# Performance work log

Hardware: AMD Instinct MI355X
Metric: run time of the kernel (lower is better)

The kernel has to match this reference:

```python
"""Hybrid bidirectional encoder block (Griffin-style gated parallel merge).

One trunk layer:
  h      = RMSNorm(x)
  proj   = h @ W_in  (single combined projection; columns partitioned into
           [ssm z | ssm xBC | ssm dt_fwd | ssm dt_bwd | attn q | attn k | attn v | gate_ssm | gate_attn])
  A-branch: Mamba-2 SSD, centred depthwise conv on x/B/C, forward + backward chunked scans
            with separate dt-bias / A per direction, summed, D skip, SiLU(z) gate, grouped RMSNorm,
            up-projection to D_MODEL
  B-branch: GQA with per-head RMS-normalised q/k, 2-D axial rotary over the (row, col) token grid,
            bidirectional softmax swept over 128-query blocks, up-projection to D_MODEL
  x      = x + W_out( sigmoid(g_ssm) * A + sigmoid(g_attn) * B )
  x      = x + W2( relu(RMSNorm(x) @ W1)^2 )
  out    = RMSNorm_final(x)
Inputs: x (BATCH, SEQ, D_MODEL) float32 plus per-layer weights stacked on a leading DEPTH axis.
Output: (BATCH, SEQ, D_MODEL).
"""
import jax, jax.numpy as jnp
from jax import lax
import numpy as np

D_MODEL = 2048
BATCH = 4
SEQ = 4096
DEPTH = 1

EPS = 1e-6
SSM_D_INNER = 2048
SSM_HEAD_DIM = 64
SSM_HEADS = SSM_D_INNER // SSM_HEAD_DIM
SSM_GROUPS = 8
SSM_STATE = 128
SSM_CONV_K = 5
SSM_CHUNK = 128
SSM_XBC = SSM_D_INNER + 2 * SSM_GROUPS * SSM_STATE
ATTN_HEAD_DIM = 128
ATTN_Q_HEADS = 16
ATTN_KV_HEADS = 4
ATTN_Q_BLOCK = 128
ROPE_THETA = 10000.0
GRID_W = 64
D_FF = 4 * D_MODEL
IN_SIZES = (SSM_D_INNER, SSM_XBC, SSM_HEADS, SSM_HEADS,
            ATTN_Q_HEADS * ATTN_HEAD_DIM, ATTN_KV_HEADS * ATTN_HEAD_DIM, ATTN_KV_HEADS * ATTN_HEAD_DIM,
            D_MODEL, D_MODEL)
N_IN = sum(IN_SIZES)


def rms_norm(x, g):
    xf = x.astype(jnp.float32)
    y = xf * lax.rsqrt(jnp.mean(xf * xf, axis=-1, keepdims=True) + EPS)
    return (y * g.astype(jnp.float32)).astype(x.dtype)


def split_points(sizes):
    pts, acc = [], 0
    for s in sizes[:-1]:
        acc += s
        pts.append(acc)
    return pts


def centred_depthwise_conv(u, w, b):
    c = u.shape[-1]
    k = w.shape[0]
    out = lax.conv_general_dilated(
        u, w.reshape(k, 1, c).astype(u.dtype), window_strides=(1,),
        padding=[(k // 2, k // 2)], dimension_numbers=("NWC", "WIO", "NWC"),
        feature_group_count=c)
    return out + b.astype(u.dtype)


def ssd_scan(xh, a, bg, cg, chunk):
    """Chunked SSD scan (one direction).
    xh (b,s,h,p) = x*dt ; a (b,s,h) = dt*A (<=0) ; bg, cg (b,s,g,n). Returns (b,s,h,p)."""
    b, s, h, p = xh.shape
    g, n = bg.shape[-2:]
    r = h // g
    c = s // chunk
    x = xh.reshape(b, c, chunk, g, r, p)
    a = a.reshape(b, c, chunk, g, r)
    bm = bg.reshape(b, c, chunk, g, n)
    cm = cg.reshape(b, c, chunk, g, n)
    a_cum = jnp.cumsum(a, axis=2)
    seg = a_cum[:, :, :, None] - a_cum[:, :, None, :]
    mask = jnp.tril(jnp.ones((chunk, chunk), dtype=bool))[:, :, None, None]
    decay = jnp.exp(jnp.where(mask, seg, -jnp.inf))
    scores = jnp.einsum('bclgn,bcsgn->bclsg', cm, bm)
    y_diag = jnp.einsum('bclsg,bclsgr,bcsgrp->bclgrp', scores, decay, x)
    decay_to_end = jnp.exp(a_cum[:, :, -1:] - a_cum)
    chunk_states = jnp.einsum('bclgn,bclgr,bclgrp->bcgrpn', bm, decay_to_end, x)
    chunk_decay = jnp.exp(a_cum[:, :, -1])

    def step(state, inp):
        st, dec = inp
        return state * dec[..., None, None] + st, state

    init = jnp.zeros((b, g, r, p, n), chunk_states.dtype)
    _, states_in = lax.scan(step, init, (jnp.moveaxis(chunk_states, 1, 0), jnp.moveaxis(chunk_decay, 1, 0)))
    states_in = jnp.moveaxis(states_in, 0, 1)
    y_off = jnp.einsum('bclgn,bcgrpn,bclgr->bclgrp', cm, states_in, jnp.exp(a_cum))
    return (y_diag + y_off).reshape(b, s, h, p)


def mamba2_bidir(z, xbc, dt_f, dt_b, conv_w, conv_b, dt_bias_f, dt_bias_b, a_log_f, a_log_b, d_skip, norm_g):
    b, s, _ = z.shape
    xbc = jax.nn.silu(centred_depthwise_conv(xbc, conv_w, conv_b))
    xs, bm, cm = jnp.split(xbc, [SSM_D_INNER, SSM_D_INNER + SSM_GROUPS * SSM_STATE], axis=-1)
    xs = xs.reshape(b, s, SSM_HEADS, SSM_HEAD_DIM)
    bm = bm.reshape(b, s, SSM_GROUPS, SSM_STATE)
    cm = cm.reshape(b, s, SSM_GROUPS, SSM_STATE)

    def direction(xs_d, bm_d, cm_d, dt_raw, dt_bias, a_log):
        dt = jax.nn.softplus(dt_raw.astype(jnp.float32) + dt_bias.astype(jnp.float32))
        a = -jnp.exp(a_log.astype(jnp.float32)) * dt
        return ssd_scan(xs_d * dt[..., None], a, bm_d, cm_d, SSM_CHUNK)

    flip = lambda t: jnp.flip(t, axis=1)
    y_f = direction(xs, bm, cm, dt_f, dt_bias_f, a_log_f)
    y_b = flip(direction(flip(xs), flip(bm), flip(cm), flip(dt_b), dt_bias_b, a_log_b))
    y = y_f + y_b + d_skip.astype(jnp.float32)[:, None] * xs
    y = y.reshape(b, s, SSM_D_INNER) * jax.nn.silu(z.astype(jnp.float32))
    y = rms_norm(y.reshape(b, s, SSM_GROUPS, SSM_D_INNER // SSM_GROUPS),
                 norm_g.reshape(SSM_GROUPS, SSM_D_INNER // SSM_GROUPS))
    return y.reshape(b, s, SSM_D_INNER).astype(z.dtype)


def axial_rope_tables(seq):
    rows = seq // GRID_W
    row = jnp.repeat(jnp.arange(rows, dtype=jnp.float32), GRID_W)
    col = jnp.tile(jnp.arange(GRID_W, dtype=jnp.float32), rows)
    half = ATTN_HEAD_DIM // 2
    inv_freq = 1.0 / (ROPE_THETA ** (jnp.arange(0, half, 2, dtype=jnp.float32) / half))
    ang = jnp.concatenate([row[:, None] * inv_freq, col[:, None] * inv_freq], axis=-1)
    return jnp.cos(ang), jnp.sin(ang)


def apply_rope(x, cos, sin):
    b, s, h, d = x.shape
    xf = x.astype(jnp.float32).reshape(b, s, h, d // 2, 2)
    x0, x1 = xf[..., 0], xf[..., 1]
    c = cos[None, :, None, :]
    sn = sin[None, :, None, :]
    out = jnp.stack([x0 * c - x1 * sn, x0 * sn + x1 * c], axis=-1)
    return out.reshape(b, s, h, d).astype(x.dtype)


def gqa_bidir_blocks(q, k, v):
    b, s, hq, d = q.shape
    hkv = k.shape[2]
    r = hq // hkv
    nblk = s // ATTN_Q_BLOCK
    scale = d ** -0.5
    qb = (q * scale).reshape(b, nblk, ATTN_Q_BLOCK, hkv, r, d).transpose(1, 0, 2, 3, 4, 5)

    def one_block(qblk):
        sc = jnp.einsum('blkrd,bskd->bkrls', qblk, k).astype(jnp.float32)
        prob = jax.nn.softmax(sc, axis=-1).astype(v.dtype)
        return jnp.einsum('bkrls,bskd->blkrd', prob, v)

    out = lax.map(one_block, qb)
    return out.transpose(1, 0, 2, 3, 4, 5).reshape(b, s, hq * d)


def setup_inputs(seed: int = 0) -> dict:
    key = jax.random.key(seed)
    ks = jax.random.split(key, 24)
    f32 = jnp.float32
    nrm = lambda k, shape, scale: jax.random.normal(k, shape, f32) * scale
    gain = lambda k, shape: 1.0 + 0.02 * jax.random.normal(k, shape, f32)
    L = DEPTH
    dt_lo, dt_hi = 1e-3, 1e-1

    def dt_bias(k):
        u = jax.random.uniform(k, (L, SSM_HEADS), f32)
        dt = jnp.exp(u * (np.log(dt_hi) - np.log(dt_lo)) + np.log(dt_lo))
        return dt + jnp.log(-jnp.expm1(-dt))

    def a_log(k):
        return jnp.log(jax.random.uniform(k, (L, SSM_HEADS), f32, 1.0, 16.0))

    return {
        "x": jax.random.normal(ks[0], (BATCH, SEQ, D_MODEL), f32),
        "g_mix": gain(ks[1], (L, D_MODEL)),
        "w_in": nrm(ks[2], (L, D_MODEL, N_IN), D_MODEL ** -0.5),
        "conv_w": nrm(ks[3], (L, SSM_CONV_K, SSM_XBC), SSM_CONV_K ** -0.5),
        "conv_b": nrm(ks[4], (L, SSM_XBC), 0.02),
        "dt_bias_f": dt_bias(ks[5]),
        "dt_bias_b": dt_bias(ks[6]),
        "a_log_f": a_log(ks[7]),
        "a_log_b": a_log(ks[8]),
        "d_skip": gain(ks[9], (L, SSM_HEADS)),
        "ssm_norm_g": gain(ks[10], (L, SSM_D_INNER)),
        "q_norm_g": gain(ks[11], (L, ATTN_HEAD_DIM)),
        "k_norm_g": gain(ks[12], (L, ATTN_HEAD_DIM)),
        "w_ssm_up": nrm(ks[13], (L, SSM_D_INNER, D_MODEL), SSM_D_INNER ** -0.5),
        "w_attn_up": nrm(ks[14], (L, ATTN_Q_HEADS * ATTN_HEAD_DIM, D_MODEL), (ATTN_Q_HEADS * ATTN_HEAD_DIM) ** -0.5),
        "w_out": nrm(ks[15], (L, D_MODEL, D_MODEL), D_MODEL ** -0.5),
        "g_mlp": gain(ks[16], (L, D_MODEL)),
        "w_mlp_in": nrm(ks[17], (L, D_MODEL, D_FF), D_MODEL ** -0.5),
        "w_mlp_out": nrm(ks[18], (L, D_FF, D_MODEL), D_FF ** -0.5),
        "g_final": gain(ks[19], (D_MODEL,)),
    }


def reference(x, g_mix, w_in, conv_w, conv_b, dt_bias_f, dt_bias_b, a_log_f, a_log_b, d_skip,
              ssm_norm_g, q_norm_g, k_norm_g, w_ssm_up, w_attn_up, w_out, g_mlp, w_mlp_in,
              w_mlp_out, g_final):
    b, s, _ = x.shape
    cos, sin = axial_rope_tables(s)
    for layer in range(DEPTH):
        h = rms_norm(x, g_mix[layer])
        proj = h @ w_in[layer]
        z, xbc, dt_f, dt_b, q, k, v, gate_a, gate_b = jnp.split(proj, split_points(IN_SIZES), axis=-1)

        y_ssm = mamba2_bidir(z, xbc, dt_f, dt_b, conv_w[layer], conv_b[layer],
                             dt_bias_f[layer], dt_bias_b[layer], a_log_f[layer], a_log_b[layer],
                             d_skip[layer], ssm_norm_g[layer])

        q = rms_norm(q.reshape(b, s, ATTN_Q_HEADS, ATTN_HEAD_DIM), q_norm_g[layer])
        k = rms_norm(k.reshape(b, s, ATTN_KV_HEADS, ATTN_HEAD_DIM), k_norm_g[layer])
        v = v.reshape(b, s, ATTN_KV_HEADS, ATTN_HEAD_DIM)
        q = apply_rope(q, cos, sin)
        k = apply_rope(k, cos, sin)
        y_attn = gqa_bidir_blocks(q, k, v)

        branch_a = y_ssm @ w_ssm_up[layer]
        branch_b = y_attn @ w_attn_up[layer]
        merged = jax.nn.sigmoid(gate_a) * branch_a + jax.nn.sigmoid(gate_b) * branch_b
        x = x + merged @ w_out[layer]
        h2 = rms_norm(x, g_mlp[layer])
        x = x + jnp.square(jax.nn.relu(h2 @ w_mlp_in[layer])) @ w_mlp_out[layer]
    return rms_norm(x, g_final)
```

## Files before the change

### kernel.hip

```cpp
#include <hip/hip_runtime.h>
#include <hip/hip_bf16.h>
#include <hip/hip_cooperative_groups.h>
#include <cstdio>
#include <cstdint>
namespace cg = cooperative_groups;

typedef unsigned short u16;
typedef short s16x4v __attribute__((ext_vector_type(4)));
typedef float f32x2v __attribute__((ext_vector_type(2)));
typedef unsigned u32x2v __attribute__((ext_vector_type(2)));
#define LAS3 __attribute__((address_space(3)))

constexpr int T_TOK = 16384, SEQ = 4096, DM = 2048, DFF = 8192, NIN = 13376;
constexpr int NPROJ_PAD = 13312;
constexpr float EPSN = 1e-6f;
constexpr size_t MiB = 1024 * 1024;
constexpr size_t WS_R0 = 0;
constexpr size_t WS_Z = 128 * MiB;
constexpr size_t WS_Q = 192 * MiB;
constexpr size_t WS_K = 256 * MiB;
constexpr size_t WS_V = 272 * MiB;
constexpr size_t WS_GA = 288 * MiB;
constexpr size_t WS_GB = 320 * MiB;
constexpr size_t WS_MG = 352 * MiB;
constexpr size_t WS_U = 128 * MiB;
constexpr size_t WS_WSSM = 416 * MiB;
constexpr size_t WS_WATT = 424 * MiB;
constexpr size_t WS_WOUT = 432 * MiB;
constexpr size_t WS_W2T = 440 * MiB;
constexpr size_t WS_DT = 472 * MiB;
constexpr size_t WS_ROPE = 476 * MiB;
constexpr size_t WS_CDEC = WS_ROPE + 64 * 1024;
constexpr size_t WS_BAR = WS_ROPE + 128 * 1024;
constexpr size_t WS_PCNT = WS_ROPE + 144 * 1024;
constexpr size_t BAR_ZERO_BYTES = 48 * 1024;
constexpr size_t WS_SSQ1 = 477 * MiB;
constexpr size_t WS_SSQ2 = WS_SSQ1;
constexpr size_t WS_W1T = 479 * MiB;
constexpr size_t WS_END = 511 * MiB;
constexpr size_t WS_DUMP = WS_ROPE + 256 * 1024;
constexpr size_t DO_H = 0, DO_WIN = 64 * MiB, DO_XBC = 0, DO_X1B = 0, DO_W1T = 64 * MiB;

constexpr int LDS_BYTES = 148 * 1024;

struct Params {
    const float* x; const float* g_mix; const float* w_in; const float* conv_w; const float* conv_b;
    const float* dt_bias_f; const float* dt_bias_b; const float* a_log_f; const float* a_log_b; const float* d_skip;
    const float* ssm_norm_g; const float* q_norm_g; const float* k_norm_g; const float* w_ssm_up; const float* w_attn_up;
    const float* w_out; const float* g_mlp; const float* w_mlp_in; const float* w_mlp_out; const float* g_final;
    float* out; unsigned char* ws; __hip_bfloat16* aq; const __hip_bfloat16* ak; const __hip_bfloat16* av; int seq; int pad;
};

__device__ __forceinline__ float bf2f(u16 v) { return __uint_as_float(((unsigned)v) << 16); }
__device__ __forceinline__ unsigned cvtpk2(float lo, float hi) { unsigned r; asm volatile("v_cvt_pk_bf16_f32 %0, %1, %2" : "=v"(r) : "v"(lo), "v"(hi)); return r; }
__device__ __forceinline__ u16 f2bf(float x) { return (u16)(cvtpk2(x, 0.f) & 0xffffu); }
__device__ __forceinline__ float lo_bf(unsigned w) { return __uint_as_float(w << 16); }
__device__ __forceinline__ float hi_bf(unsigned w) { return __uint_as_float(w & 0xffff0000u); }
__device__ __forceinline__ float sigmoidf_(float x) { return __builtin_amdgcn_rcpf(1.f + __expf(-x)); }
__device__ __forceinline__ float siluf_(float x) { return x * __builtin_amdgcn_rcpf(1.f + __expf(-x)); }

__device__ __forceinline__ int opaque_tid() { int t = threadIdx.x; asm volatile("" : "+v"(t)); return t; }

namespace pg8 {
#define PG8_LAS __attribute__((address_space(3)))
typedef unsigned short bf16_t;
typedef short bf16x8 __attribute__((ext_vector_type(8)));
typedef float f32x4 __attribute__((ext_vector_type(4)));
typedef unsigned u32x4 __attribute__((ext_vector_type(4)));
constexpr int BM = 256, BK = 64, HALF = 128, HTB = HALF * BK * 2  , STAGE_BYTES = 8 * HTB, NXCD = 8, WGM = 8;

__host__ __device__ __forceinline__ int lds_byte(int r, int c) { const int st = (r >> 4) * 2 + (c >> 5), rr = r & 15, cc = c & 31, ob = rr * 64 + cc * 2; return st * 1024 + (ob ^ (((ob >> 9) & 1) << 5)); }
__host__ __device__ __forceinline__ void stage_rc(int b, int& R, int& C) { const int st = b / 1024, sb = b % 1024, swz = sb ^ (((sb >> 9) & 1) << 5); R = (st >> 1) * 16 + swz / 64; C = (st & 1) * 32 + (swz % 64) / 2; }
__host__ __device__ __forceinline__ int perm32(int rho) { const int n = rho >> 4, i = rho & 15; return 8 * (i >> 2) + 4 * n + (i & 3); }

struct Unit { int pm, pn; };
struct Gemm { const bf16_t* A; const bf16_t* Bt; int M, N, K; const bf16_t* A2; const bf16_t* Bt2; };

struct StaticOrder {
    int nM, nN, nwg, G, c;
    __host__ __device__ void init(int M, int N, int G_, int c_) { nM = M / BM; nN = N / BM; nwg = nM * nN; G = G_; c = c_; }
    __host__ __device__ bool next(int i, Unit& u) const {
        const long L = (long)i * G + c; if (L >= nwg) return false;
        int wgid = (int)L; { const int q = nwg / NXCD, r = nwg % NXCD, xcd = wgid % NXCD, off = wgid / NXCD; wgid = (xcd < r ? xcd * (q + 1) : r * (q + 1) + (xcd - r) * q) + off; }
        const int nig = WGM * nN, gid = wgid / nig, fm = gid * WGM, gsz = (nM - fm) < WGM ? (nM - fm) : WGM;
        u.pm = fm + ((wgid % nig) % gsz); u.pn = (wgid % nig) / gsz; return true;
    }
    __device__ __forceinline__ void a_ready(const Unit&) const {}
    __device__ __forceinline__ void done(const Unit&) const {}
// ... 328 lines not shown
struct XcdBarrier {
    unsigned* bar; unsigned x;
    volatile LAS unsigned* st;
};

__device__ __forceinline__ XcdBarrier xcd_barrier_post(unsigned* bar, volatile LAS unsigned* st) {
    XcdBarrier b; b.bar = bar; b.x = xb_xcc_id(); b.st = st;
    if (threadIdx.x == 0) (void)xb_add(&bar[XB_XCNT(b.x)], 1u);
    return b;
}
__device__ __forceinline__ void xcd_barrier_complete(unsigned* bar, unsigned x, unsigned& nloc, unsigned& nx) {
    const unsigned G = gridDim.x * gridDim.y * gridDim.z;
    unsigned sum, cnt, mine, sp = 0u;
    for (;;) {
        sum = 0u; cnt = 0u; mine = 0u;
#pragma unroll
        for (unsigned j = 0; j < 16; ++j) { const unsigned c = xb_ld(&bar[XB_XCNT(j)]); sum += c; cnt += (c > 0u) ? 1u : 0u; mine = (j == x) ? c : mine; }
        if (sum == G) break;
        __builtin_amdgcn_s_sleep(1);
        if ((++sp & 255u) == 0u) { if (xb_ld(&bar[XB_TMO])) break; if (sp > XB_SPIN_CAP) { atomicAdd(&bar[XB_TMO], 1u); break; } }
    }
    nloc = mine > 0u ? mine : 1u; nx = cnt > 0u ? cnt : 1u;
}

__device__ __forceinline__ void xcd_barrier(const XcdBarrier& b) {
    asm volatile("s_waitcnt vmcnt(0)" ::: "memory");
    __syncthreads();
    if (threadIdx.x == 0) {
        unsigned* bar = b.bar;
        __builtin_amdgcn_s_waitcnt(0);
        unsigned nloc = b.st[0], nx = b.st[1];
        if (nloc == 0u) { xcd_barrier_complete(bar, b.x, nloc, nx); b.st[0] = nloc; b.st[1] = nx; }
        const unsigned old = xb_add(&bar[XB_XSUB(b.x)], 1u);
        const unsigned gen = old / nloc;
        if (old + 1u == (gen + 1u) * nloc) {
            __builtin_amdgcn_fence(__ATOMIC_RELEASE, "agent");
            asm volatile("s_waitcnt vmcnt(0)" ::: "memory");
            const unsigned og = xb_add(&bar[XB_TOP], 1u);
            const unsigned tg = og / nx;
            if (og + 1u == (tg + 1u) * nx) xb_add(&bar[XB_TOPGEN], 1u);
            else XB_SPIN(xb_ld(&bar[XB_TOPGEN]) == tg, bar);
            __builtin_amdgcn_fence(__ATOMIC_ACQUIRE, "agent");
            xb_add(&bar[XB_XGEN(b.x)], 1u);
            asm volatile("s_waitcnt vmcnt(0)" ::: "memory");
        } else {
            XB_SPIN(xb_ld(&bar[XB_XGEN(b.x)]) == gen, bar);
            __builtin_amdgcn_fence(__ATOMIC_ACQUIRE, "agent");
            asm volatile("s_waitcnt vmcnt(0)" ::: "memory");
        }
    }
    __syncthreads();
}


__device__ __forceinline__ void panel_sync(unsigned* cnt, unsigned need) {
    asm volatile("s_waitcnt vmcnt(0)" ::: "memory");
    __syncthreads();
    if (threadIdx.x == 0) {
        __builtin_amdgcn_s_waitcnt(0);
        __builtin_amdgcn_fence(__ATOMIC_RELEASE, "agent");
        asm volatile("s_waitcnt vmcnt(0)" ::: "memory");
        (void)xb_add(cnt, 1u);
        unsigned sp = 0u;
        while (xb_ld(cnt) < need) { __builtin_amdgcn_s_sleep(1); if (++sp > (1u << 20)) break; }
        __builtin_amdgcn_fence(__ATOMIC_ACQUIRE, "agent");
        asm volatile("s_waitcnt vmcnt(0)" ::: "memory");
    }
    __syncthreads();
}
namespace att {
using bf16 = __hip_bfloat16;
constexpr int   D = 128, NW = 8, QBLK = 32, KVBLK = 64;
constexpr float SCALE = 0.088388347648318440f;
constexpr float THR = 8.f;
constexpr int SDEPTH = 2;
constexpr int LDQ = 2048, LDK = 512, LDO = 2048;
constexpr size_t SHM_V = KVBLK * D * 2, SHM_K = KVBLK * D * 2, SHM_ATTN = 2 * SHM_V + 2 * SHM_K + NW * 64 * 4;
using bf16x8 = __attribute__((ext_vector_type(8))) short;
using s16x4  = __attribute__((ext_vector_type(4))) short;
using f32x16 = __attribute__((ext_vector_type(16))) float;
using f32x8  = __attribute__((ext_vector_type(8))) float;
using u32x4  = __attribute__((ext_vector_type(4))) unsigned;
#define KSWZ(row, colB) ((row) * 256 + ((colB) ^ (((row) & 7) << 4)))
#define SBAR() __builtin_amdgcn_sched_barrier(0)
__device__ __forceinline__ int crow(int r, int hi) { return (r & 3) + 8 * (r >> 2) + 4 * hi; }
__device__ __forceinline__ unsigned cvtpk(float lo, float hi) {
  unsigned r; asm volatile("v_cvt_pk_bf16_f32 %0, %1, %2" : "=v"(r) : "v"(lo), "v"(hi)); return r;
}
template <typename TIn> struct Stage;
template <> struct Stage<bf16>  { using T = bf16x8;
  __device__ static __forceinline__ T ld8(const bf16* p) { return *reinterpret_cast<const bf16x8*>(p); }
  __device__ static __forceinline__ bf16x8 tobf(T x) { return x; } };
template <> struct Stage<float> { using T = f32x8;
  __device__ static __forceinline__ T ld8(const float* p) { return *reinterpret_cast<const f32x8*>(p); }
  __device__ static __forceinline__ bf16x8 tobf(T x) {
    u32x4 w = {cvtpk(x[0], x[1]), cvtpk(x[2], x[3]), cvtpk(x[4], x[5]), cvtpk(x[6], x[7])}; return *reinterpret_cast<bf16x8*>(&w); } };

__device__ __forceinline__ void partialSM(f32x16& p0, f32x16& p1, float& m_reg, float& mn, float& alpha) {
  constexpr float C = SCALE * 1.4426950408889634f;
  float pmax = p0[0]; for (int r = 1; r < 16; ++r) pmax = fmaxf(pmax, p0[r]); for (int r = 0; r < 16; ++r) pmax = fmaxf(pmax, p1[r]);
  { auto rr = __builtin_amdgcn_permlane32_swap(__float_as_uint(pmax), __float_as_uint(pmax), false, false);
    pmax = fmaxf(__uint_as_float(rr[0]), __uint_as_float(rr[1])); }
  if (__builtin_expect(__all(pmax - m_reg <= THR / SCALE), 1)) { mn = m_reg; alpha = 1.f; }
  else { mn = fmaxf(m_reg, pmax); alpha = __builtin_amdgcn_exp2f((m_reg - mn) * C); m_reg = mn; }
  float mnC = -mn * C;
  for (int r = 0; r < 16; ++r) p0[r] = fmaf(p0[r], C, mnC); for (int r = 0; r < 16; ++r) p1[r] = fmaf(p1[r], C, mnC);
  for (int r = 0; r < 16; ++r) p0[r] = __builtin_amdgcn_exp2f(p0[r]);
}
__device__ __forceinline__ void finishSM(f32x16& p0, f32x16& p1, float alpha, float& l_reg, bf16x8& pa0, bf16x8& pa1, bf16x8& pa2, bf16x8& pa3) {
  for (int r = 0; r < 16; ++r) p1[r] = __builtin_amdgcn_exp2f(p1[r]);
  float ps = 0; for (int r = 0; r < 16; ++r) ps += p0[r]; for (int r = 0; r < 16; ++r) ps += p1[r];
  { auto rr = __builtin_amdgcn_permlane32_swap(__float_as_uint(ps), __float_as_uint(ps), false, false);
    ps = __uint_as_float(rr[0]) + __uint_as_float(rr[1]); }
  l_reg = l_reg * alpha + ps;
#define PK4(P, BASE, OUT) do { unsigned a0 = cvtpk(P[BASE + 0], P[BASE + 1]), a1 = cvtpk(P[BASE + 2], P[BASE + 3]);   \
    unsigned b0 = cvtpk(P[BASE + 4], P[BASE + 5]), b1 = cvtpk(P[BASE + 6], P[BASE + 7]);                              \
    auto r0 = __builtin_amdgcn_permlane32_swap(a0, b0, false, false); auto r1 = __builtin_amdgcn_permlane32_swap(a1, b1, false, false); \
    u32x4 w = {r0[0], r1[0], r0[1], r1[1]}; OUT = *reinterpret_cast<bf16x8*>(&w); } while (0)
  PK4(p0, 0, pa0); PK4(p0, 8, pa1); PK4(p1, 0, pa2); PK4(p1, 8, pa3);
#undef PK4
}
__device__ __forceinline__ void qkt(f32x16& p0, f32x16& p1, const bf16* Ks, const bf16x8* qr, int r32, int hi) {
// ... 108 lines not shown
typedef short bf16x8v __attribute__((ext_vector_type(8)));
typedef float f32x4v __attribute__((ext_vector_type(4)));
typedef unsigned u32x4v __attribute__((ext_vector_type(4)));
#define MFMA16(a, b, c) __builtin_amdgcn_mfma_f32_16x16x32_bf16((a), (b), (c), 0, 0, 0)
__device__ __forceinline__ s16x4v tr_read16(const unsigned char* p) { return __builtin_amdgcn_ds_read_tr16_b64_v4i16((LAS3 s16x4v*)(p)); }
__device__ __forceinline__ bf16x8v pack_bf8(const float* m) { u32x4v w; w.x = cvtpk2(m[0], m[1]); w.y = cvtpk2(m[2], m[3]); w.z = cvtpk2(m[4], m[5]); w.w = cvtpk2(m[6], m[7]); return *reinterpret_cast<bf16x8v*>(&w); }
__device__ __forceinline__ void unpack_bf8(u32x4v w, float* f) { f[0] = lo_bf(w.x); f[1] = hi_bf(w.x); f[2] = lo_bf(w.y); f[3] = hi_bf(w.y); f[4] = lo_bf(w.z); f[5] = hi_bf(w.z); f[6] = lo_bf(w.w); f[7] = hi_bf(w.w); }

__device__ __forceinline__ int win_dest_row(int n) {
    if (n < 2048) return 4096 + n;
    if (n < 6144) return 9216 + (n - 2048);
    if (n < 6208) return 13312 + (n - 6144);
    if (n < 8256) return 6144 + (n - 6208);
    if (n < 8768) return 8192 + (n - 8256);
    if (n < 9280) return 8704 + (n - 8768);
    if (n < 11328) return n - 9280;
    return 2048 + (n - 11328);
}
struct WtDesc { const float* W; u16* Wt; const float* ks; int N, K, k0, n0, drow0; };
__device__ __forceinline__ void wt_load(const WtDesc& d, f32x4v (&v)[4]) {
    const int tid = opaque_tid(), kr = tid >> 3, c4 = tid & 7;
#pragma unroll
    for (int i = 0; i < 4; ++i) { const int k = d.k0 + kr + 64 * i; v[i] = __builtin_nontemporal_load((const f32x4v*)(d.W + (size_t)k * d.N + d.n0 + c4 * 4)); if (d.ks) { const float s = d.ks[k]; v[i] *= s; } }
}
__device__ __forceinline__ void wt_to_lds(const f32x4v (&v)[4], u16* L) {
    const int tid = opaque_tid(), kr = tid >> 3, c4 = tid & 7;
#pragma unroll
    for (int i = 0; i < 4; ++i) { const int kl = kr + 64 * i, ksw = kl ^ ((c4 >> 1) << 3);
#pragma unroll
        for (int e = 0; e < 4; ++e) L[(c4 * 4 + e) * 264 + ksw] = f2bf(v[i][e]); }
}
__device__ __forceinline__ void wt_from_lds(const WtDesc& d, const u16* L) {
    const int tid = opaque_tid(), n = tid >> 4, kk = tid & 15, sw = (n >> 3) & 3;
    const u32x4v a = *(const u32x4v*)(L + n * 264 + (((2 * kk) ^ sw) << 3));
    const u32x4v b = *(const u32x4v*)(L + n * 264 + (((2 * kk + 1) ^ sw) << 3));
    u16* dst = d.Wt + (size_t)(d.drow0 + n) * d.K + d.k0 + kk * 16;
    *(u32x4v*)dst = a; *(u32x4v*)(dst + 8) = b;
}
__device__ __forceinline__ WtDesc wt_desc_prep(const Params& P, int it) {
    unsigned char* ws = P.ws; unsigned char* dob = (unsigned char*)P.out; WtDesc d; d.ks = nullptr;
    if (it < 3344) { const int nt = it >> 3, kt = it & 7; d.W = P.w_in; d.N = NIN; d.K = DM; d.Wt = (u16*)(dob + DO_WIN); d.k0 = kt * 256; d.n0 = nt * 32; d.drow0 = win_dest_row(nt * 32); }
    else { const int j = it - 3344, mat = j >> 9, r = j & 511, nt = r >> 3, kt = r & 7;
        d.W = mat == 0 ? P.w_ssm_up : (mat == 1 ? P.w_attn_up : P.w_out); d.Wt = (u16*)(ws + (mat == 0 ? WS_WSSM : (mat == 1 ? WS_WATT : WS_WOUT)));
        d.N = DM; d.K = DM; d.k0 = kt * 256; d.n0 = nt * 32; d.drow0 = nt * 32; }
    return d;
}
__device__ __forceinline__ WtDesc wt_desc_w1(const Params& P, int it) {
    WtDesc d; const int nt = it >> 3, kt = it & 7; d.W = P.w_mlp_in; d.Wt = (u16*)(P.ws + WS_W1T); d.ks = P.g_mlp; d.N = DFF; d.K = DM; d.k0 = kt * 256; d.n0 = nt * 32; d.drow0 = nt * 32; return d;
}
__device__ __forceinline__ WtDesc wt_desc_w2(const Params& P, int it) {
    WtDesc d; d.ks = nullptr; const int nt = it >> 5, kt = it & 31; d.W = P.w_mlp_out; d.Wt = (u16*)(P.ws + WS_W2T); d.N = DM; d.K = DFF; d.k0 = kt * 256; d.n0 = nt * 32; d.drow0 = nt * 32; return d;
}
template <int WHICH> __device__ __forceinline__ void wt_loop(const Params& P, u16* L, int lo, int hi, int rank, int count) {
    int it = lo + rank; f32x4v v[4]; WtDesc d{};
#define WT_DESC(i_) (WHICH == 0 ? wt_desc_prep(P, (i_)) : (WHICH == 1 ? wt_desc_w1(P, (i_)) : wt_desc_w2(P, (i_))))
    if (it < hi) { d = WT_DESC(it); wt_load(d, v); }
    for (; it < hi; it += count) {
        wt_to_lds(v, L);
        __syncthreads();
        WtDesc dn = d; const int itn = it + count;
        if (itn < hi) { dn = WT_DESC(itn); wt_load(dn, v); }
        wt_from_lds(d, L);
        __syncthreads();
        d = dn;
    }
#undef WT_DESC
}
__device__ void phase_prep(const Params& P, unsigned char* lds) {
    u16* L = (u16*)lds; const int tid = opaque_tid(), G = gridDim.x;
    unsigned char* ws = P.ws; unsigned char* dob = (unsigned char*)P.out;
    wt_loop<0>(P, L, 0, 3344 + 1536, blockIdx.x, G);
    for (int e = blockIdx.x * 512 + tid; e < 2048; e += G * 512) { const int pos = e >> 5, j = e & 31;
        double inv = 1.0; for (int q = 0; q < j; ++q) inv *= 0.74989420933245582730;
        const double rev = (double)pos * inv * 0.15915494309189533577; const float fr = (float)(rev - floor(rev));
        float* tab = (float*)(ws + WS_ROPE); tab[2 * e] = __builtin_amdgcn_cosf(fr); tab[2 * e + 1] = __builtin_amdgcn_sinf(fr); }
    { const int lane = tid & 63; u16* H = (u16*)(dob + DO_H);
      int row = blockIdx.x * 8 + (tid >> 6); f32x4v v[8];
      if (row < T_TOK) {
#pragma unroll
          for (int i = 0; i < 8; ++i) v[i] = __builtin_nontemporal_load((const f32x4v*)(P.x + (size_t)row * DM + (i * 64 + lane) * 4)); }
      for (; row < T_TOK; row += G * 8) {
          f32x4v c[8]; float s = 0.f;
#pragma unroll
          for (int i = 0; i < 8; ++i) { c[i] = v[i]; s += c[i][0] * c[i][0] + c[i][1] * c[i][1] + c[i][2] * c[i][2] + c[i][3] * c[i][3]; }
          const int rn = row + G * 8;
          if (rn < T_TOK) {
#pragma unroll
              for (int i = 0; i < 8; ++i) v[i] = __builtin_nontemporal_load((const f32x4v*)(P.x + (size_t)rn * DM + (i * 64 + lane) * 4)); }
#pragma unroll
          for (int o = 32; o; o >>= 1) s += __shfl_xor(s, o);
          const float rstd = __builtin_amdgcn_rsqf(s * (1.f / DM) + EPSN);
#pragma unroll
          for (int i = 0; i < 8; ++i) { const f32x4v g4 = *(const f32x4v*)(P.g_mix + (i * 64 + lane) * 4); const f32x4v y = c[i] * rstd * g4;
              u32x2v w; w.x = cvtpk2(y[0], y[1]); w.y = cvtpk2(y[2], y[3]); *(u32x2v*)(H + (size_t)row * DM + (i * 64 + lane) * 4) = w; } } }
}

__device__ void phase_dt(const Params& P, unsigned char* lds) {
    const int tid = opaque_tid(), w = tid >> 6, lane = tid & 63, quad = lane >> 4, l15 = lane & 15;
    const u16* H = (const u16*)((unsigned char*)P.out + DO_H); const u16* W = (const u16*)((unsigned char*)P.out + DO_WIN) + (size_t)13312 * DM;
    float* D = (float*)(P.ws + WS_DT); float* red = (float*)lds;
    for (int rb = blockIdx.x; rb < T_TOK / 64; rb += gridDim.x) {
        f32x4v acc[4][4];
#pragma unroll
        for (int i = 0; i < 4; ++i)
#pragma unroll
            for (int j = 0; j < 4; ++j) acc[i][j] = (f32x4v){0.f, 0.f, 0.f, 0.f};
        const u16* Hb = H + (size_t)(rb * 64 + l15) * DM + w * 256 + quad * 8; const u16* Wb = W + (size_t)l15 * DM + w * 256 + quad * 8;
#pragma unroll 1
        for (int half = 0; half < 2; ++half) {
            bf16x8v a[4][4], b[4][4];
#pragma unroll
            for (int ks = 0; ks < 4; ++ks)
#pragma unroll
                for (int i = 0; i < 4; ++i) { a[ks][i] = *(const bf16x8v*)(Hb + (size_t)(i * 16) * DM + (half * 4 + ks) * 32); b[ks][i] = *(const bf16x8v*)(Wb + (size_t)(i * 16) * DM + (half * 4 + ks) * 32); }
#pragma unroll
            for (int ks = 0; ks < 4; ++ks)
#pragma unroll
                for (int i = 0; i < 4; ++i)
// ... 274 lines not shown
                    const bf16x8v xfr = {lo[0], lo[1], lo[2], lo[3], hi[0], hi[1], hi[2], hi[3]};
                    y[pb] = MFMA16(xfr, afr, y[pb]); }
            }
            const float el = __expf(acl);
#pragma unroll
            for (int ks = 0; ks < 4; ++ks) { float cf[8]; unpack_bf8(*reinterpret_cast<const u32x4v*>(&cfr[ks]), cf);
#pragma unroll
                for (int e = 0; e < 8; ++e) cf[e] *= el;
                const bf16x8v a = pack_bf8(cf);
#pragma unroll
                for (int pb = 0; pb < 4; ++pb) { const bf16x8v sf = *(const bf16x8v*)(S2 + ((hl * 2 + dir) * 64 + (l15 >> 2) * 16 + pb * 4 + (l15 & 3)) * PB + (ks * 32 + quad * 8) * 2); y[pb] = MFMA16(sf, a, y[pb]); } }
        }
        const float Dh = P.d_skip[h];
        { float xv[16], zv[16], o[16];
          unpack_bf8(*(const u32x4v*)(Ximg + l * PX + (hh * 64 + quad * 16) * 2), xv); unpack_bf8(*(const u32x4v*)(Ximg + l * PX + (hh * 64 + quad * 16 + 8) * 2), xv + 8);
          unpack_bf8(zq0, zv); unpack_bf8(zq1, zv + 8);
#pragma unroll
          for (int pb = 0; pb < 4; ++pb)
#pragma unroll
              for (int j = 0; j < 4; ++j) { const int c = pb * 4 + j; const float yv = (y[pb][j] + Dh * xv[c]) * siluf_(zv[c]); ssq += yv * yv; o[c] = yv; }
          *(bf16x8v*)(ZO + zoff) = pack_bf8(o); *(bf16x8v*)(ZO + zoff + 8) = pack_bf8(o + 8); }
    }
    }
#undef SSD_SLOAD
#undef SSD_SWRITE
    ssq += __shfl_xor(ssq, 16); ssq += __shfl_xor(ssq, 32);
    const float rstd = __builtin_amdgcn_rsqf(ssq * (1.f / 256.f) + EPSN);
    { u32x4v zq[4][2];
#pragma unroll
      for (int hh = 0; hh < 4; ++hh) { const size_t zoff = (size_t)(t0 + l) * 2048 + g * 256 + hh * 64 + quad * 16; zq[hh][0] = *(const u32x4v*)(ZO + zoff); zq[hh][1] = *(const u32x4v*)(ZO + zoff + 8); }
#pragma unroll
      for (int hh = 0; hh < 4; ++hh) { const size_t zoff = (size_t)(t0 + l) * 2048 + g * 256 + hh * 64 + quad * 16; const float* ngp = P.ssm_norm_g + g * 256 + hh * 64 + quad * 16;
        float v[16], o[16]; unpack_bf8(zq[hh][0], v); unpack_bf8(zq[hh][1], v + 8);
#pragma unroll
        for (int q4 = 0; q4 < 4; ++q4) { const f32x4v ng = *(const f32x4v*)(ngp + q4 * 4);
#pragma unroll
            for (int j = 0; j < 4; ++j) o[q4 * 4 + j] = v[q4 * 4 + j] * rstd * ng[j]; }
        *(bf16x8v*)(ZO + zoff) = pack_bf8(o); *(bf16x8v*)(ZO + zoff + 8) = pack_bf8(o + 8); } }
}
#ifndef DUPMASK
#define DUPMASK 0
#endif
__global__ void __launch_bounds__(512, 2) fwd_megakernel(Params P) {
    extern __shared__ __attribute__((aligned(16))) unsigned char lds[];
    cg::grid_group grid = cg::this_grid();
    const int G = gridDim.x, bid = blockIdx.x, tid = opaque_tid();
    unsigned char* ws = P.ws; unsigned char* dob = (unsigned char*)P.out;
    PG8_LAS unsigned char* glds = (PG8_LAS unsigned char*)lds;

    unsigned* barw = (unsigned*)(ws + WS_BAR);
    volatile LAS unsigned* bst = (volatile LAS unsigned*)(glds + LDS_BYTES - 16); if (tid < 4) bst[tid] = 0u;
    __syncthreads();
    const XcdBarrier xbar = xcd_barrier_post(barw, bst);
    const bool panel_ok = (G == 256); int mypm = 0; { pg8::StaticOrder S0; S0.init(T_TOK, DM, G, bid); pg8::Unit u0; if (S0.next(0, u0)) mypm = u0.pm; }
    unsigned* pcnt = (unsigned*)(ws + WS_PCNT);
    if (P.seq < 0) grid.sync();
    if (DUPMASK & (4 | 32)) { phase_prep(P, lds); __syncthreads(); }
    phase_prep(P, lds);
    xcd_barrier(xbar);
    phase_dt(P, lds);
    const int late = (bid >> 3) & 1, hrank = ((bid >> 4) << 3) | (bid & 7);
    const int hrem = (G & 15) - 8 * late, hcount = (G >> 4) * 8 + (hrem < 0 ? 0 : (hrem > 8 ? 8 : hrem));
    if (late) wt_loop<1>(P, (u16*)lds, 0, 1024, hrank, hcount);
    { pg8::Gemm g{(const u16*)(dob + DO_H), (const u16*)(dob + DO_WIN), T_TOK, NPROJ_PAD, DM}; pg8::StaticOrder S; S.init(T_TOK, NPROJ_PAD, G, bid);
      pg8::EpiProj E{ws}; if (DUPMASK & 1) pg8::gemm_phase<pg8::EpiProj, pg8::StaticOrder, true, true>(glds, g, S, E);
      pg8::gemm_phase<pg8::EpiProj, pg8::StaticOrder, true, true>(glds, g, S, E); }
    if (!late) wt_loop<1>(P, (u16*)lds, 1024, 2048, hrank, hcount);
    xcd_barrier(xbar);
    if (DUPMASK & (4 | 64)) phase_conv(P);
    phase_conv(P);
    phase_knorm_rope(P);
    xcd_barrier(xbar);
    for (int it = bid; it < 1024; it += G) {
        const int round = it >> 8, blk = it & 255, xcd = blk & 7, slot = blk >> 3, kvh = xcd & 3, sub = (xcd >> 2) * 32 + slot, hq = kvh * 4 + (sub >> 4), qb = sub & 15;
        const size_t tokq = (size_t)round * SEQ + qb * 256;
        const long q0 = (long)tokq * 2048 + hq * 128, k0 = (long)round * SEQ * 512 + kvh * 128;
        att::bf16* Qb = P.aq + q0; const att::bf16* Kh = P.ak + k0; const att::bf16* Vh = P.av + k0;
        __syncthreads();
        if (DUPMASK & 2) { att::attn_dense_body<att::bf16>(Qb, Kh, Vh, (att::bf16*)(ws + WS_DUMP) + (blk & 7) * 128, P.seq, (char*)lds, P.q_norm_g, (const float*)(ws + WS_ROPE), qb * 256); __syncthreads(); }
        att::attn_dense_body<att::bf16>(Qb, Kh, Vh, Qb, P.seq, (char*)lds, P.q_norm_g, (const float*)(ws + WS_ROPE), qb * 256);
    }
    __syncthreads();
    ssd_chunk_states_all(P, lds);
    xcd_barrier(xbar);
    if (DUPMASK & (8 | 128)) phase_scan<true>(P);
    phase_scan<false>(P);
    xcd_barrier(xbar);
    if (DUPMASK & 8) for (int it = bid; it < 1024; it += G) ssd_output<true>(P, lds, it);
    for (int it = bid; it < 1024; it += G) ssd_output<false>(P, lds, it);
    xcd_barrier(xbar);
    { pg8::StaticOrder S; S.init(T_TOK, DM, G, bid);
      pg8::Gemm g{(const u16*)(ws + WS_Z), (const u16*)(ws + WS_WSSM), T_TOK, DM, DM, (const u16*)(ws + WS_Q), (const u16*)(ws + WS_WATT)};
      pg8::EpiGate2 E{ws + WS_GA, ws + WS_GB, (u16*)(ws + WS_MG)};
      pg8::gemm_phase<pg8::EpiGate2, pg8::StaticOrder, true, true, true>(glds, g, S, E); }
    if (panel_ok) panel_sync(pcnt + (size_t)mypm * 64, 4u); else xcd_barrier(xbar);
    { pg8::Gemm g{(const u16*)(ws + WS_MG), (const u16*)(ws + WS_WOUT), T_TOK, DM, DM}; pg8::StaticOrder S; S.init(T_TOK, DM, G, bid);
      pg8::EpiResB<0> E{P.x, (u16*)(ws + WS_R0), (float*)(ws + WS_SSQ1)}; pg8::gemm_phase<pg8::EpiResB<0>, pg8::StaticOrder, true, true>(glds, g, S, E); }
    xcd_barrier(xbar);
    if (late) wt_loop<2>(P, (u16*)lds, 0, 1024, hrank, hcount);
    { pg8::Gemm g{(const u16*)(ws + WS_R0), (const u16*)(ws + WS_W1T), T_TOK, DFF, DM}; pg8::StaticOrder S; S.init(T_TOK, DFF, G, bid);
      pg8::EpiMlpIn E{(u16*)(ws + WS_U), (const float*)(ws + WS_SSQ1)}; if (DUPMASK & (1 | 256)) pg8::gemm_phase<pg8::EpiMlpIn, pg8::StaticOrder, true, true>(glds, g, S, E); pg8::gemm_phase<pg8::EpiMlpIn, pg8::StaticOrder, true, true>(glds, g, S, E); }
    if (!late) wt_loop<2>(P, (u16*)lds, 1024, 2048, hrank, hcount);
    xcd_barrier(xbar);
    { pg8::Gemm g{(const u16*)(ws + WS_U), (const u16*)(ws + WS_W2T), T_TOK, DM, DFF}; pg8::StaticOrder S; S.init(T_TOK, DM, G, bid);
      pg8::EpiResB<1> E{nullptr, (u16*)(ws + WS_R0), (float*)(ws + WS_SSQ2)}; pg8::gemm_phase<pg8::EpiResB<1>, pg8::StaticOrder, true, true>(glds, g, S, E); }
    if (panel_ok) panel_sync(pcnt + (size_t)(64 + mypm) * 64, 4u); else xcd_barrier(xbar);
    { const int lane = tid & 63; const float* SS = (const float*)(ws + WS_SSQ2); const u16* X2 = (const u16*)(ws + WS_R0);
      const int row_end = panel_ok ? mypm * 256 + (bid >> 6) * 64 + 64 : T_TOK, row_step = panel_ok ? 8 : G * 8;
      int row = panel_ok ? mypm * 256 + (bid >> 6) * 64 + (tid >> 6) : bid * 8 + (tid >> 6); u32x4v nq[4]; float ns = 0.f;
      if (row < row_end) { ns = SS[(size_t)row * 32 + (lane & 31)];
#pragma unroll
          for (int i = 0; i < 4; ++i) nq[i] = *(const u32x4v*)(X2 + (size_t)row * DM + (i * 64 + lane) * 8); }
      for (; row < row_end; row += row_step) {
          u32x4v xq[4]; float s = ns;
#pragma unroll
          for (int i = 0; i < 4; ++i) xq[i] = nq[i];
          { const int rn = row + row_step; if (rn < row_end) { ns = SS[(size_t)rn * 32 + (lane & 31)];
#pragma unroll
              for (int i = 0; i < 4; ++i) nq[i] = *(const u32x4v*)(X2 + (size_t)rn * DM + (i * 64 + lane) * 8); } }
#pragma unroll
          for (int o = 16; o; o >>= 1) s += __shfl_xor(s, o);
          const float rstd = __builtin_amdgcn_rsqf(s * (1.f / DM) + EPSN);
          float* xr = P.out + (size_t)row * DM;
#pragma unroll
          for (int i = 0; i < 4; ++i) { const int cidx = (i * 64 + lane) * 8; float v[8]; unpack_bf8(xq[i], v);
              const f32x4v g0 = *(const f32x4v*)(P.g_final + cidx), g1 = *(const f32x4v*)(P.g_final + cidx + 4);
              f32x4v o0, o1;
#pragma unroll
              for (int j = 0; j < 4; ++j) { o0[j] = v[j] * rstd * g0[j]; o1[j] = v[4 + j] * rstd * g1[j]; }
              *(f32x4v*)(xr + cidx) = o0; *(f32x4v*)(xr + cidx + 4) = o1; } } }
}

extern "C" void kernel_launch(void* const* d_in, const int* in_sizes, int n_in, void* d_out, int out_size, void* d_ws, size_t ws_size, hipStream_t stream) {
    static int grid_blocks = 0;
    if (grid_blocks == 0) {
        if (n_in != 20 || in_sizes[0] != T_TOK * DM || out_size != T_TOK * DM || ws_size < WS_END) {
            fprintf(stderr, "kernel_launch: shape mismatch n_in %d in0 %d out %d ws %zu (need %zu)\n", n_in, n_in > 0 ? in_sizes[0] : -1, out_size, ws_size, (size_t)WS_END); grid_blocks = -1; return; }
        int dev = 0, cus = 0, per_cu = 0;
        (void)hipGetDevice(&dev); (void)hipDeviceGetAttribute(&cus, hipDeviceAttributeMultiprocessorCount, dev);
        if (hipFuncSetAttribute((const void*)fwd_megakernel, hipFuncAttributeMaxDynamicSharedMemorySize, LDS_BYTES) != hipSuccess) { fprintf(stderr, "kernel_launch: hipFuncSetAttribute failed\n"); grid_blocks = -1; return; }
        if (hipOccupancyMaxActiveBlocksPerMultiprocessor(&per_cu, (const void*)fwd_megakernel, 512, LDS_BYTES) != hipSuccess || per_cu < 1) { fprintf(stderr, "kernel_launch: occupancy query says %d\n", per_cu); per_cu = 1; }
        (void)hipGetLastError();
        grid_blocks = cus * 1;
    }
    if (grid_blocks < 0) return;
    Params p{};
    p.x = (const float*)d_in[0]; p.g_mix = (const float*)d_in[1]; p.w_in = (const float*)d_in[2]; p.conv_w = (const float*)d_in[3]; p.conv_b = (const float*)d_in[4];
    p.dt_bias_f = (const float*)d_in[5]; p.dt_bias_b = (const float*)d_in[6]; p.a_log_f = (const float*)d_in[7]; p.a_log_b = (const float*)d_in[8]; p.d_skip = (const float*)d_in[9];
    p.ssm_norm_g = (const float*)d_in[10]; p.q_norm_g = (const float*)d_in[11]; p.k_norm_g = (const float*)d_in[12]; p.w_ssm_up = (const float*)d_in[13]; p.w_attn_up = (const float*)d_in[14];
    p.w_out = (const float*)d_in[15]; p.g_mlp = (const float*)d_in[16]; p.w_mlp_in = (const float*)d_in[17]; p.w_mlp_out = (const float*)d_in[18]; p.g_final = (const float*)d_in[19];
    p.out = (float*)d_out; p.ws = (unsigned char*)d_ws; p.seq = SEQ; p.pad = 0; p.aq = (__hip_bfloat16*)((unsigned char*)d_ws + WS_Q); p.ak = (const __hip_bfloat16*)((unsigned char*)d_ws + WS_K); p.av = (const __hip_bfloat16*)((unsigned char*)d_ws + WS_V);
    if (hipMemsetAsync((unsigned char*)d_ws + WS_BAR, 0, BAR_ZERO_BYTES, stream) != hipSuccess) { fprintf(stderr, "kernel_launch: memset of the barrier words failed\n"); return; }
    void* args[] = {&p};
    hipError_t e = hipLaunchCooperativeKernel((const void*)fwd_megakernel, dim3(grid_blocks), dim3(512), args, LDS_BYTES, stream);
    if (e != hipSuccess) fprintf(stderr, "kernel_launch: cooperative launch failed: %s (grid %d)\n", hipGetErrorString(e), grid_blocks);
}
```

Baseline: 3.096 ms.

## Double-buffer weight transpose loop and replace panel syncs with grid barriers

The weight-transpose loop now keeps two tiles in flight with separate register sets and two LDS buffers, so global loads for the next tiles overlap the LDS round-trip of the current one. The per-panel counter synchronisation before the out-projection GEMM and before the final RMSNorm is removed and replaced with the generic XCD barrier. The final norm therefore uses a plain grid-strided row assignment, and the memset covers only the barrier words. This trades finer-grained dependency waits for a simpler full barrier, and uses more registers and LDS in the transpose phase.

```diff
diff --git a/kernel.hip b/kernel.hip
--- a/kernel.hip
+++ b/kernel.hip
@@ -32,8 +32,6 @@
 constexpr size_t WS_ROPE = 476 * MiB;
 constexpr size_t WS_CDEC = WS_ROPE + 64 * 1024;
 constexpr size_t WS_BAR = WS_ROPE + 128 * 1024;
-constexpr size_t WS_PCNT = WS_ROPE + 144 * 1024;
-constexpr size_t BAR_ZERO_BYTES = 48 * 1024;
 constexpr size_t WS_SSQ1 = 477 * MiB;
 constexpr size_t WS_SSQ2 = WS_SSQ1;
 constexpr size_t WS_W1T = 479 * MiB;
@@ -468,22 +466,6 @@
     __syncthreads();
 }
 
-
-__device__ __forceinline__ void panel_sync(unsigned* cnt, unsigned need) {
-    asm volatile("s_waitcnt vmcnt(0)" ::: "memory");
-    __syncthreads();
-    if (threadIdx.x == 0) {
-        __builtin_amdgcn_s_waitcnt(0);
-        __builtin_amdgcn_fence(__ATOMIC_RELEASE, "agent");
-        asm volatile("s_waitcnt vmcnt(0)" ::: "memory");
-        (void)xb_add(cnt, 1u);
-        unsigned sp = 0u;
-        while (xb_ld(cnt) < need) { __builtin_amdgcn_s_sleep(1); if (++sp > (1u << 20)) break; }
-        __builtin_amdgcn_fence(__ATOMIC_ACQUIRE, "agent");
-        asm volatile("s_waitcnt vmcnt(0)" ::: "memory");
-    }
-    __syncthreads();
-}
 namespace att {
 using bf16 = __hip_bfloat16;
 constexpr int   D = 128, NW = 8, QBLK = 32, KVBLK = 64;
@@ -698,18 +680,26 @@
     WtDesc d; d.ks = nullptr; const int nt = it >> 5, kt = it & 31; d.W = P.w_mlp_out; d.Wt = (u16*)(P.ws + WS_W2T); d.N = DM; d.K = DFF; d.k0 = kt * 256; d.n0 = nt * 32; d.drow0 = nt * 32; return d;
 }
 template <int WHICH> __device__ __forceinline__ void wt_loop(const Params& P, u16* L, int lo, int hi, int rank, int count) {
-    int it = lo + rank; f32x4v v[4]; WtDesc d{};
+    int it = lo + rank; f32x4v vA[4], vB[4]; WtDesc dA{}, dB{};
+    u16* L1 = L + 32 * 264;
 #define WT_DESC(i_) (WHICH == 0 ? wt_desc_prep(P, (i_)) : (WHICH == 1 ? wt_desc_w1(P, (i_)) : wt_desc_w2(P, (i_))))
-    if (it < hi) { d = WT_DESC(it); wt_load(d, v); }
-    for (; it < hi; it += count) {
-        wt_to_lds(v, L);
-        __syncthreads();
-        WtDesc dn = d; const int itn = it + count;
-        if (itn < hi) { dn = WT_DESC(itn); wt_load(dn, v); }
-        wt_from_lds(d, L);
-        __syncthreads();
-        d = dn;
-    }
+    if (it < hi) { dA = WT_DESC(it); wt_load(dA, vA); }
+    if (it + count < hi) { dB = WT_DESC(it + count); wt_load(dB, vB); }
+    __syncthreads();
+    for (; it < hi; it += 2 * count) {
+        { wt_to_lds(vA, L);
+          __syncthreads();
+          const WtDesc dcur = dA; const int itn = it + 2 * count;
+          if (itn < hi) { dA = WT_DESC(itn); wt_load(dA, vA); }
+          wt_from_lds(dcur, L); }
+        if (it + count < hi) {
+          wt_to_lds(vB, L1);
+          __syncthreads();
+          const WtDesc dcur = dB; const int itn = it + 3 * count;
+          if (itn < hi) { dB = WT_DESC(itn); wt_load(dB, vB); }
+          wt_from_lds(dcur, L1); }
+    }
+    __syncthreads();
 #undef WT_DESC
 }
 __device__ void phase_prep(const Params& P, unsigned char* lds) {
@@ -1090,8 +1080,6 @@
     volatile LAS unsigned* bst = (volatile LAS unsigned*)(glds + LDS_BYTES - 16); if (tid < 4) bst[tid] = 0u;
     __syncthreads();
     const XcdBarrier xbar = xcd_barrier_post(barw, bst);
-    const bool panel_ok = (G == 256); int mypm = 0; { pg8::StaticOrder S0; S0.init(T_TOK, DM, G, bid); pg8::Unit u0; if (S0.next(0, u0)) mypm = u0.pm; }
-    unsigned* pcnt = (unsigned*)(ws + WS_PCNT);
     if (P.seq < 0) grid.sync();
     if (DUPMASK & (4 | 32)) { phase_prep(P, lds); __syncthreads(); }
     phase_prep(P, lds);
@@ -1131,7 +1119,7 @@
       pg8::Gemm g{(const u16*)(ws + WS_Z), (const u16*)(ws + WS_WSSM), T_TOK, DM, DM, (const u16*)(ws + WS_Q), (const u16*)(ws + WS_WATT)};
       pg8::EpiGate2 E{ws + WS_GA, ws + WS_GB, (u16*)(ws + WS_MG)};
       pg8::gemm_phase<pg8::EpiGate2, pg8::StaticOrder, true, true, true>(glds, g, S, E); }
-    if (panel_ok) panel_sync(pcnt + (size_t)mypm * 64, 4u); else xcd_barrier(xbar);
+    xcd_barrier(xbar);
     { pg8::Gemm g{(const u16*)(ws + WS_MG), (const u16*)(ws + WS_WOUT), T_TOK, DM, DM}; pg8::StaticOrder S; S.init(T_TOK, DM, G, bid);
       pg8::EpiResB<0> E{P.x, (u16*)(ws + WS_R0), (float*)(ws + WS_SSQ1)}; pg8::gemm_phase<pg8::EpiResB<0>, pg8::StaticOrder, true, true>(glds, g, S, E); }
     xcd_barrier(xbar);
@@ -1142,18 +1130,17 @@
     xcd_barrier(xbar);
     { pg8::Gemm g{(const u16*)(ws + WS_U), (const u16*)(ws + WS_W2T), T_TOK, DM, DFF}; pg8::StaticOrder S; S.init(T_TOK, DM, G, bid);
       pg8::EpiResB<1> E{nullptr, (u16*)(ws + WS_R0), (float*)(ws + WS_SSQ2)}; pg8::gemm_phase<pg8::EpiResB<1>, pg8::StaticOrder, true, true>(glds, g, S, E); }
-    if (panel_ok) panel_sync(pcnt + (size_t)(64 + mypm) * 64, 4u); else xcd_barrier(xbar);
+    xcd_barrier(xbar);
     { const int lane = tid & 63; const float* SS = (const float*)(ws + WS_SSQ2); const u16* X2 = (const u16*)(ws + WS_R0);
-      const int row_end = panel_ok ? mypm * 256 + (bid >> 6) * 64 + 64 : T_TOK, row_step = panel_ok ? 8 : G * 8;
-      int row = panel_ok ? mypm * 256 + (bid >> 6) * 64 + (tid >> 6) : bid * 8 + (tid >> 6); u32x4v nq[4]; float ns = 0.f;
-      if (row < row_end) { ns = SS[(size_t)row * 32 + (lane & 31)];
+      int row = bid * 8 + (tid >> 6); u32x4v nq[4]; float ns = 0.f;
+      if (row < T_TOK) { ns = SS[(size_t)row * 32 + (lane & 31)];
 #pragma unroll
           for (int i = 0; i < 4; ++i) nq[i] = *(const u32x4v*)(X2 + (size_t)row * DM + (i * 64 + lane) * 8); }
-      for (; row < row_end; row += row_step) {
+      for (; row < T_TOK; row += G * 8) {
           u32x4v xq[4]; float s = ns;
 #pragma unroll
           for (int i = 0; i < 4; ++i) xq[i] = nq[i];
-          { const int rn = row + row_step; if (rn < row_end) { ns = SS[(size_t)rn * 32 + (lane & 31)];
+          { const int rn = row + G * 8; if (rn < T_TOK) { ns = SS[(size_t)rn * 32 + (lane & 31)];
 #pragma unroll
               for (int i = 0; i < 4; ++i) nq[i] = *(const u32x4v*)(X2 + (size_t)rn * DM + (i * 64 + lane) * 8); } }
 #pragma unroll
@@ -1188,7 +1175,7 @@
     p.ssm_norm_g = (const float*)d_in[10]; p.q_norm_g = (const float*)d_in[11]; p.k_norm_g = (const float*)d_in[12]; p.w_ssm_up = (const float*)d_in[13]; p.w_attn_up = (const float*)d_in[14];
     p.w_out = (const float*)d_in[15]; p.g_mlp = (const float*)d_in[16]; p.w_mlp_in = (const float*)d_in[17]; p.w_mlp_out = (const float*)d_in[18]; p.g_final = (const float*)d_in[19];
     p.out = (float*)d_out; p.ws = (unsigned char*)d_ws; p.seq = SEQ; p.pad = 0; p.aq = (__hip_bfloat16*)((unsigned char*)d_ws + WS_Q); p.ak = (const __hip_bfloat16*)((unsigned char*)d_ws + WS_K); p.av = (const __hip_bfloat16*)((unsigned char*)d_ws + WS_V);
-    if (hipMemsetAsync((unsigned char*)d_ws + WS_BAR, 0, BAR_ZERO_BYTES, stream) != hipSuccess) { fprintf(stderr, "kernel_launch: memset of the barrier words failed\n"); return; }
+    if (hipMemsetAsync((unsigned char*)d_ws + WS_BAR, 0, XCD_BAR_WORDS * sizeof(unsigned), stream) != hipSuccess) { fprintf(stderr, "kernel_launch: memset of the barrier words failed\n"); return; }
     void* args[] = {&p};
     hipError_t e = hipLaunchCooperativeKernel((const void*)fwd_megakernel, dim3(grid_blocks), dim3(512), args, LDS_BYTES, stream);
     if (e != hipSuccess) fprintf(stderr, "kernel_launch: cooperative launch failed: %s (grid %d)\n", hipGetErrorString(e), grid_blocks);
```

Result: no change. 3.068 ms (-0.9%).
